# Kernel tuning notes

Measured on AMD Instinct MI355X. Metric: run time of the kernel, lower is better.

Reference implementation:

```python
"""One inference step of a Hymba-style hybrid decoder layer stack (DEPTH layers) serving two request groups
with the same weights.

Every layer: x += W_out( concat[ HGRN2 head group , differential-attention head group ] ) with both groups
reading ONE combined input projection of RMSNorm(x); then x += SwiGLU(RMSNorm(x)); final RMSNorm.

Inputs:
  x_prompt   (BATCH, SEQ, D_MODEL)          new sequences, positions 0..SEQ-1
  x_sample   (DEC_BATCH, DEC_SEQ, D_MODEL)  new tokens at positions PAST_LEN..PAST_LEN+DEC_SEQ-1
  cache_k    (DEPTH, N_PHYS, PAGE_SIZE, A_HEADS, 2, A_DK)  paged differential-attention keys (two maps)
  cache_v    (DEPTH, N_PHYS, PAGE_SIZE, A_HEADS, A_DV)     paged values
  state_hgrn (DEPTH, DEC_BATCH, R_HEADS, R_DK, R_DV)       HGRN2 recurrent matrix state
  page_table (DEC_BATCH, N_PAGES) int32, N_PAGES = PAST_LEN // PAGE_SIZE
  weights (see setup_inputs)
Output tuple:
  (y_prompt  (BATCH, SEQ, D_MODEL),
   y_sample  (DEC_BATCH, DEC_SEQ, D_MODEL),
   k_prompt  (DEPTH, BATCH, SEQ, A_HEADS, 2, A_DK),
   v_prompt  (DEPTH, BATCH, SEQ, A_HEADS, A_DV),
   s_prompt  (DEPTH, BATCH, R_HEADS, R_DK, R_DV),
   k_sample  (DEPTH, DEC_BATCH, DEC_SEQ, A_HEADS, 2, A_DK),
   v_sample  (DEPTH, DEC_BATCH, DEC_SEQ, A_HEADS, A_DV),
   s_sample  (DEPTH, DEC_BATCH, R_HEADS, R_DK, R_DV))
"""
import math
import jax, jax.numpy as jnp
from jax import lax
import numpy as np

D_MODEL = 1024
BATCH = 2
SEQ = 8192
DEPTH = 1
DEC_BATCH = 128
DEC_SEQ = 1
PAST_LEN = 2048
PAGE_SIZE = 128

MIX_WIDTH = D_MODEL
R_WIDTH = MIX_WIDTH // 2
A_WIDTH = MIX_WIDTH - R_WIDTH
R_EXPAND = 128
R_HEADS = R_WIDTH // R_EXPAND
R_DK = R_EXPAND
R_DV = R_WIDTH // R_HEADS
A_HEADS = 4
A_DV = A_WIDTH // A_HEADS
A_DK = A_DV // 2
D_FF = -(-8 * D_MODEL // (3 * 256)) * 256
CHUNK = 64
Q_BLOCK = 128
EPS = 1e-6
PROJ_SIZES = (R_HEADS * R_DK, R_HEADS * R_DK, R_WIDTH, R_WIDTH,
              2 * A_HEADS * A_DK, 2 * A_HEADS * A_DK, A_WIDTH)
D_IN = sum(PROJ_SIZES)


def rmsnorm(x, g):
    xf = x.astype(jnp.float32)
    y = xf * lax.rsqrt(jnp.mean(xf * xf, axis=-1, keepdims=True) + EPS)
    return (y * g.astype(jnp.float32)).astype(x.dtype)


def project(h, w_in_l, lb_l):
    """Combined input projection; columns partitioned among all head groups."""
    B, T, _ = h.shape
    p = jnp.einsum('btd,de->bte', h, w_in_l)
    offs = np.cumsum(PROJ_SIZES)[:-1].tolist()
    rq, rf, ri, rg, aq, ak, av = jnp.split(p, offs, axis=-1)
    f = lb_l + (1.0 - lb_l) * jax.nn.sigmoid(rf.astype(jnp.float32))
    logf = jnp.log(f).reshape(B, T, R_HEADS, R_DK)
    rk = (1.0 - f).reshape(B, T, R_HEADS, R_DK)
    rq = jax.nn.silu(rq.astype(jnp.float32)).reshape(B, T, R_HEADS, R_DK)
    rv = ri.astype(jnp.float32).reshape(B, T, R_HEADS, R_DV)
    aq = aq.reshape(B, T, A_HEADS, 2, A_DK)
    ak = ak.reshape(B, T, A_HEADS, 2, A_DK)
    av = av.reshape(B, T, A_HEADS, A_DV)
    return rq, rk, rv, logf, rg, aq, ak, av


def hgrn_chunked(q, k, v, logf, s0):
    """Chunkwise exact form of S_t = diag(f_t) S_{t-1} + k_t v_t^T, o_t = S_t^T q_t.
    q,k,logf: (B,T,H,DK) f32; v: (B,T,H,DV); s0: (B,H,DK,DV)."""
    B, T, H, DK = q.shape
    DV = v.shape[-1]
    n = T // CHUNK

    def to_chunks(a):
        return a.reshape(B, n, CHUNK, H, a.shape[-1]).transpose(1, 0, 3, 2, 4)

    causal = jnp.tril(jnp.ones((CHUNK, CHUNK), dtype=bool))[:, :, None]

    def step(S, blk):
        qb, kb, vb, gb = blk
        b = jnp.cumsum(gb, axis=2)
        o_inter = jnp.einsum('bhtk,bhkv->bhtv', qb * jnp.exp(b), S)
        rel = b[:, :, :, None, :] - b[:, :, None, :, :]
        decay = jnp.exp(jnp.where(causal, rel, -jnp.inf))
        A = jnp.einsum('bhtk,bhsk,bhtsk->bhts', qb, kb, decay)
        o = o_inter + jnp.einsum('bhts,bhsv->bhtv', A, vb)
        b_last = b[:, :, -1:, :]
        S_new = jnp.exp(b_last[:, :, 0, :])[..., None] * S + jnp.einsum(
            'bhsk,bhsv->bhkv', kb * jnp.exp(b_last - b), vb)
        return S_new, o

    S_fin, o = lax.scan(step, s0, (to_chunks(q), to_chunks(k), to_chunks(v), to_chunks(logf)))
    o = o.transpose(1, 0, 3, 2, 4).reshape(B, T, H, DV)
    return o, S_fin


def hgrn_recurrent(q, k, v, logf, s0):
    """Per-token form of the same recurrence, continuing from carried state s0."""
    def step(S, xs):
        qt, kt, vt, gt = xs
        S = jnp.exp(gt)[..., None] * S + kt[..., None] * vt[..., None, :]
        return S, jnp.einsum('bhk,bhkv->bhv', qt, S)

    S_fin, o = lax.scan(step, s0, (q.swapaxes(0, 1), k.swapaxes(0, 1),
                                   v.swapaxes(0, 1), logf.swapaxes(0, 1)))
    return o.swapaxes(0, 1), S_fin


def diff_attend(q, k, v, q_pos, lam, lam_init, subln_l):
    """Differential attention (NoPE). q (B,Q,H,2,DK), k (B,K,H,2,DK), v (B,K,H,DV); key j at position j."""
    s = jnp.einsum('bqhmd,bkhmd->bhmqk', q.astype(jnp.float32), k.astype(jnp.float32)) * (A_DK ** -0.5)
    mask = jnp.arange(k.shape[1])[None, :] <= q_pos[:, None]
    p = jax.nn.softmax(jnp.where(mask, s, -jnp.inf), axis=-1)
    attn = p[:, :, 0] - lam * p[:, :, 1]
    o = jnp.einsum('bhqk,bkhv->bqhv', attn, v.astype(jnp.float32))
    return rmsnorm(o, subln_l) * (1.0 - lam_init)


def diff_prompt(aq, ak, av, lam, lam_init, subln_l):
    B, T = aq.shape[:2]
    nb = T // Q_BLOCK
    qb = aq.reshape(B, nb, Q_BLOCK, A_HEADS, 2, A_DK).transpose(1, 0, 2, 3, 4, 5)
    pos = jnp.arange(T).reshape(nb, Q_BLOCK)
    o = lax.map(lambda a: diff_attend(a[0], ak, av, a[1], lam, lam_init, subln_l), (qb, pos))
    return o.transpose(1, 0, 2, 3, 4).reshape(B, T, A_HEADS, A_DV)


def diff_sample(aq, ak, av, cache_k_l, cache_v_l, page_table, lam, lam_init, subln_l):
    DB, T = aq.shape[:2]
    past = page_table.shape[1] * PAGE_SIZE
    k_past = cache_k_l[page_table].reshape(DB, past, A_HEADS, 2, A_DK)
    v_past = cache_v_l[page_table].reshape(DB, past, A_HEADS, A_DV)
    k = jnp.concatenate([k_past.astype(ak.dtype), ak], axis=1)
    v = jnp.concatenate([v_past.astype(av.dtype), av], axis=1)
    q_pos = past + jnp.arange(T)
    return diff_attend(aq, k, v, q_pos, lam, lam_init, subln_l)


def merge(o_r, g, o_a, r_gnorm_l, w_out_l, dtype):
    B, T = o_r.shape[:2]
    o_r = rmsnorm(o_r, r_gnorm_l) * jax.nn.silu(g.astype(jnp.float32)).reshape(B, T, R_HEADS, R_DV)
    o = jnp.concatenate([o_r.reshape(B, T, R_WIDTH), o_a.reshape(B, T, A_WIDTH)], axis=-1).astype(dtype)
    return jnp.einsum('bte,ed->btd', o, w_out_l)


def swiglu(h, wg, wu, wd):
    return jnp.einsum('btf,fd->btd', jax.nn.silu(jnp.einsum('btd,df->btf', h, wg)) * jnp.einsum('btd,df->btf', h, wu), wd)


def setup_inputs(seed: int = 0) -> dict:
    key = jax.random.key(seed)
    ks = jax.random.split(key, 24)
    n_pages = PAST_LEN // PAGE_SIZE
    n_phys = (DEC_BATCH * n_pages * 5) // 4
    f32 = jnp.float32
    nrm = lambda k, shape, s: jax.random.normal(k, shape, f32) * s
    x_prompt = nrm(ks[0], (BATCH, SEQ, D_MODEL), 1.0)
    x_sample = nrm(ks[1], (DEC_BATCH, DEC_SEQ, D_MODEL), 1.0)
    cache_k = nrm(ks[2], (DEPTH, n_phys, PAGE_SIZE, A_HEADS, 2, A_DK), 1.0)
    cache_v = nrm(ks[3], (DEPTH, n_phys, PAGE_SIZE, A_HEADS, A_DV), 1.0)
    state_hgrn = nrm(ks[4], (DEPTH, DEC_BATCH, R_HEADS, R_DK, R_DV), 0.5)
    page_table = jax.random.permutation(ks[5], n_phys)[:DEC_BATCH * n_pages].reshape(DEC_BATCH, n_pages).astype(jnp.int32)
    return {
        "x_prompt": x_prompt,
        "x_sample": x_sample,
        "cache_k": cache_k,
        "cache_v": cache_v,
        "state_hgrn": state_hgrn,
        "page_table": page_table,
        "w_in": nrm(ks[6], (DEPTH, D_MODEL, D_IN), D_MODEL ** -0.5),
        "w_out": nrm(ks[7], (DEPTH, MIX_WIDTH, D_MODEL), MIX_WIDTH ** -0.5),
        "lb_param": nrm(ks[8], (DEPTH + 1, R_HEADS * R_DK), 0.1),
        "r_gnorm": 1.0 + nrm(ks[9], (DEPTH, R_DV), 0.02),
        "lam_q1": nrm(ks[10], (DEPTH, A_DK), 0.1),
        "lam_k1": nrm(ks[11], (DEPTH, A_DK), 0.1),
        "lam_q2": nrm(ks[12], (DEPTH, A_DK), 0.1),
        "lam_k2": nrm(ks[13], (DEPTH, A_DK), 0.1),
        "a_subln": 1.0 + nrm(ks[14], (DEPTH, A_DV), 0.02),
        "norm_mix": 1.0 + nrm(ks[15], (DEPTH, D_MODEL), 0.02),
        "norm_ffn": 1.0 + nrm(ks[16], (DEPTH, D_MODEL), 0.02),
        "w_gate": nrm(ks[17], (DEPTH, D_MODEL, D_FF), D_MODEL ** -0.5),
        "w_up": nrm(ks[18], (DEPTH, D_MODEL, D_FF), D_MODEL ** -0.5),
        "w_down": nrm(ks[19], (DEPTH, D_FF, D_MODEL), D_FF ** -0.5),
        "norm_final": 1.0 + nrm(ks[20], (D_MODEL,), 0.02),
    }


def reference(x_prompt, x_sample, cache_k, cache_v, state_hgrn, page_table, w_in, w_out, lb_param,
              r_gnorm, lam_q1, lam_k1, lam_q2, lam_k2, a_subln, norm_mix, norm_ffn, w_gate, w_up,
              w_down, norm_final):
    hp, hs = x_prompt, x_sample
    B = x_prompt.shape[0]
    lb_all = jnp.cumsum(jax.nn.softmax(lb_param.astype(jnp.float32), axis=0), axis=0)
    kp, vp, sp, kss, vss, sss = [], [], [], [], [], []
    for l in range(DEPTH):
        lam_init = 0.8 - 0.6 * math.exp(-0.3 * l)
        lam = (jnp.exp(jnp.sum(lam_q1[l].astype(jnp.float32) * lam_k1[l].astype(jnp.float32)))
               - jnp.exp(jnp.sum(lam_q2[l].astype(jnp.float32) * lam_k2[l].astype(jnp.float32))) + lam_init)
        rq, rk, rv, logf, rg, aq, ak, av = project(rmsnorm(hp, norm_mix[l]), w_in[l], lb_all[l])
        s0 = jnp.zeros((B, R_HEADS, R_DK, R_DV), jnp.float32)
        o_r, s_new = hgrn_chunked(rq, rk, rv, logf, s0)
        o_a = diff_prompt(aq, ak, av, lam, lam_init, a_subln[l])
        hp = hp + merge(o_r, rg, o_a, r_gnorm[l], w_out[l], hp.dtype)
        hp = hp + swiglu(rmsnorm(hp, norm_ffn[l]), w_gate[l], w_up[l], w_down[l])
        kp.append(ak); vp.append(av); sp.append(s_new)
        rq, rk, rv, logf, rg, aq, ak, av = project(rmsnorm(hs, norm_mix[l]), w_in[l], lb_all[l])
        o_r, s_new = hgrn_recurrent(rq, rk, rv, logf, state_hgrn[l].astype(jnp.float32))
        o_a = diff_sample(aq, ak, av, cache_k[l], cache_v[l], page_table, lam, lam_init, a_subln[l])
        hs = hs + merge(o_r, rg, o_a, r_gnorm[l], w_out[l], hs.dtype)
        hs = hs + swiglu(rmsnorm(hs, norm_ffn[l]), w_gate[l], w_up[l], w_down[l])
        kss.append(ak); vss.append(av); sss.append(s_new)
    y_prompt = rmsnorm(hp, norm_final)
    y_sample = rmsnorm(hs, norm_final)
    k_prompt = jnp.stack(kp)
    v_prompt = jnp.stack(vp)
    s_prompt = jnp.stack(sp)
    k_sample = jnp.stack(kss)
    v_sample = jnp.stack(vss)
    s_sample = jnp.stack(sss)
    return (y_prompt, y_sample, k_prompt, v_prompt, s_prompt, k_sample, v_sample, s_sample)
```

## Files before the change

### kernel.hip

```cpp
#include <hip/hip_runtime.h>
#include <hip/hip_bf16.h>
#include <cstdio>
#include <cstdint>

constexpr int DM = 1024, NBATCH = 2, SEQ = 8192, MP = NBATCH * SEQ, MS = 128, MT = MP + MS;
constexpr int DIN = 3584, DFF = 2816, NGU = 2 * DFF;
constexpr int NPAGES = 16, PAGE = 128;
constexpr int CH = 64, NCH = SEQ / CH, NHU = NBATCH * 4 * NCH;
constexpr float EPS = 1e-6f;
constexpr float LOG2E = 1.4426950408889634f, LN2 = 0.6931471805599453f;
constexpr float LAM_INIT = 0.2f;

#define GAS __attribute__((address_space(1)))
#define LAS __attribute__((address_space(3)))
typedef unsigned short bf16;
typedef unsigned v4u __attribute__((ext_vector_type(4)));
typedef unsigned v2u __attribute__((ext_vector_type(2)));
typedef float f32x4 __attribute__((ext_vector_type(4)));
typedef float f32x16 __attribute__((ext_vector_type(16)));
typedef short bf16x8 __attribute__((ext_vector_type(8)));
typedef GAS unsigned gu32;
#define RLX_AGENT __ATOMIC_RELAXED, __HIP_MEMORY_SCOPE_AGENT
#define LDS_WAIT() asm volatile("s_waitcnt lgkmcnt(0)" ::: "memory")
#define VM_WAIT() asm volatile("s_waitcnt vmcnt(0)" ::: "memory")
// ... 196 lines not shown
    for (;;) {
        const bool has_next = S.next(ui + 1, nxt);
        const char* nA = has_next ? (const char*)g.A + (size_t)nxt.pm * tstep : cA; const char* nB = has_next ? (const char*)g.Bt + (size_t)nxt.pn * tstep : cB;
        for (int t = 0; t < nt; t += 2) {
            const bool last = (t == nt - 2);
            const char* a1 = cA + (size_t)(t + 1) * kstep;
            const char* a2 = last ? nA : cA + (size_t)(t + 2) * kstep; const char* b2 = last ? nB : cB + (size_t)(t + 2) * kstep;
            const char* a3 = a2 + kstep; const char* b3 = b2 + kstep;
            if (last && has_next) S.a_ready(nxt);
            if constexpr (SP2) {
            PG8_LDB(B0, 0, 0); PG8_LDB(B1, 0, 1); PG8_SCHED; PG8_LDA(At, 0, 0); PG8_STAGE(PG8_SA(1, 1), a1 + hstep, voffA);
            PG8_WAIT_V(8); PG8_WAIT_L(0); PG8_BAR; PG8_MMA(0, 0, At, B0); PG8_MMA(0, 1, At, B1); PG8_BAR; PG8_SCHED;
            PG8_LDA(At, 0, 1); PG8_STAGE(PG8_SB(0, 0), b2, voffB); PG8_STAGE(PG8_SB(0, 1), b2 + hstep, voffB); PG8_STAGE(PG8_SA(0, 0), a2, voffA);
            PG8_WAIT_V(8); PG8_WAIT_L(0); PG8_BAR; PG8_MMA(1, 0, At, B0); PG8_MMA(1, 1, At, B1); PG8_BAR; PG8_SCHED;
            PG8_LDB(B0, 1, 0); PG8_LDB(B1, 1, 1); PG8_SCHED; PG8_LDA(At, 1, 0); PG8_STAGE(PG8_SA(0, 1), a2 + hstep, voffA);
            PG8_WAIT_V(8); PG8_WAIT_L(0); PG8_BAR; PG8_MMA(0, 0, At, B0); PG8_MMA(0, 1, At, B1); PG8_BAR; PG8_SCHED;
            PG8_LDA(At, 1, 1); PG8_STAGE(PG8_SB(1, 0), b3, voffB); PG8_STAGE(PG8_SB(1, 1), b3 + hstep, voffB); PG8_STAGE(PG8_SA(1, 0), a3, voffA);
            PG8_WAIT_V(8); PG8_WAIT_L(0); PG8_BAR; PG8_MMA(1, 0, At, B0); PG8_MMA(1, 1, At, B1); PG8_BAR; PG8_SCHED;
            } else {
            PG8_LDB(B0, 0, 0); PG8_SCHED; PG8_LDA(At, 0, 0); PG8_STAGE(PG8_SA(1, 1), a1 + hstep, voffA);
            PG8_WAIT_L(8); PG8_BAR; PG8_WAIT_L(0); PG8_MMA(0, 0, At, B0); PG8_BAR; PG8_SCHED;
            PG8_LDB(B1, 0, 1); PG8_STAGE(PG8_SB(0, 0), b2, voffB);
            PG8_BAR; PG8_WAIT_L(0); PG8_MMA(0, 1, At, B1); PG8_BAR;
            PG8_LDA(At, 0, 1); PG8_STAGE(PG8_SA(0, 0), a2, voffA);
            PG8_BAR; PG8_WAIT_L(0); PG8_MMA(1, 0, At, B0); PG8_BAR; PG8_SCHED;
            PG8_STAGE(PG8_SB(0, 1), b2 + hstep, voffB);
            PG8_WAIT_V(6); PG8_BAR; PG8_MMA(1, 1, At, B1); PG8_BAR;
            PG8_LDB(B0, 1, 0); PG8_SCHED; PG8_LDA(At, 1, 0); PG8_STAGE(PG8_SA(0, 1), a2 + hstep, voffA);
            PG8_WAIT_L(8); PG8_BAR; PG8_WAIT_L(0); PG8_MMA(0, 0, At, B0); PG8_BAR; PG8_SCHED;
            PG8_LDB(B1, 1, 1); PG8_STAGE(PG8_SB(1, 0), b3, voffB);
            PG8_BAR; PG8_WAIT_L(0); PG8_MMA(0, 1, At, B1); PG8_BAR;
            PG8_LDA(At, 1, 1); PG8_STAGE(PG8_SA(1, 0), a3, voffA);
            PG8_BAR; PG8_WAIT_L(0); PG8_MMA(1, 0, At, B0); PG8_BAR; PG8_SCHED;
            PG8_STAGE(PG8_SB(1, 1), b3 + hstep, voffB);
            PG8_WAIT_V(6); PG8_BAR; PG8_MMA(1, 1, At, B1); PG8_BAR;
            }
        }
        if constexpr (ALIGN_EPI) { if (wr == 0) PG8_BAR; }
        if constexpr (!Epi::AFTER_DRAIN) { E(acc, cur, wr, wc, fr, fq); S.done(cur); }
        if (!has_next) break;
#pragma unroll
        for (int a = 0; a < 2; ++a)
#pragma unroll
            for (int b = 0; b < 2; ++b)
#pragma unroll
                for (int m = 0; m < 4; ++m)
#pragma unroll
                    for (int n = 0; n < 2; ++n) acc[a][b][m][n] = (f32x4){0.f, 0.f, 0.f, 0.f};
        cur = nxt; cA = nA; cB = nB; ++ui;
        if constexpr (ALIGN_EPI) { if (wr == 1) PG8_BAR; }
    }
    PG8_WAIT_V(0);
    if constexpr (!ALIGN_EPI) { if (wr == 0) PG8_BAR; }
    PG8_BAR;
    if constexpr (Epi::AFTER_DRAIN) { E.fused(acc, cur, wr, wc, fr, fq, lds, wid, lane); S.done(cur); }
#undef PG8_SA
#undef PG8_SB
#undef PG8_STAGE
#undef PG8_LDA
#undef PG8_LDB
#undef PG8_MMA
#undef PG8_WAIT_V
#undef PG8_WAIT_L
#undef PG8_BAR
#undef PG8_SCHED
}
}
namespace att {
typedef short s16x4 __attribute__((ext_vector_type(4)));
constexpr int NW = 8, QBLK = 32, KVBLK = 64, QB = 128, D = 128, PITCH = 512, OPITCH = 1024;
constexpr int SHM_V = KVBLK * D * 2, SHM_K = KVBLK * D * 2;
constexpr int LDS_WS = 2 * SHM_V + 2 * SHM_K, LDS_XCH = LDS_WS + NW * 64 * 4, LDS_BYTES = LDS_XCH + 4 * 32 * 128 * 4;
constexpr float SCALE = 0.125f, THR = 8.f;
constexpr unsigned WBIG = 0x40000000u;
#define KSWZ(row, colB) ((row) * 256 + ((colB) ^ (((row) & 7) << 4)))
#define SBAR() __builtin_amdgcn_sched_barrier(0)
__device__ __forceinline__ int v_st(int k, int c) { const int kk = (k & ~0xC) | ((k & 4) << 1) | ((k & 8) >> 1); return ((kk >> 3) * 4 + (c >> 5)) * 512 + ((kk & 7) * 32 + (c & 31)) * 2; }
__device__ __forceinline__ int v_rd_base(int lane) { return ((lane & 3) << 3) | (((lane >> 2) & 3) << 6) | (((lane >> 4) & 1) << 5) | (((lane >> 5) & 1) << 8); }
constexpr int v_rd_off(int d0, int ks, int half) { return d0 * 512 + ks * 4096 + half * 2048; }
__device__ __forceinline__ int crow(int r, int hi) { return (r & 3) + 8 * (r >> 2) + 4 * hi; }
__device__ __forceinline__ unsigned cvtpk(float lo, float hi) { unsigned r; asm volatile("v_cvt_pk_bf16_f32 %0, %1, %2" : "=v"(r) : "v"(lo), "v"(hi)); return r; }
__device__ __forceinline__ bf16x8 load8(const bf16* p) { return *reinterpret_cast<const bf16x8*>(p); }
__device__ __forceinline__ void mask_tile(f32x16& p0, f32x16& p1, int dq, unsigned W) {
    const float NEG = -__builtin_inff();
#pragma unroll
    for (int r = 0; r < 16; ++r) {
        const int c = (r & 3) + 8 * (r >> 2);
        if ((unsigned)(dq - c) >= W) p0[r] = NEG;
        if ((unsigned)(dq - c - 32) >= W) p1[r] = NEG;
    }
}
__device__ __forceinline__ void partialSM(f32x16& p0, f32x16& p1, float& m_reg, float& mn, float& alpha) {
    float pmax = p0[0];
#pragma unroll
    for (int r = 1; r < 16; ++r) pmax = fmaxf(pmax, p0[r]);
#pragma unroll
    for (int r = 0; r < 16; ++r) pmax = fmaxf(pmax, p1[r]);
    { auto rr = __builtin_amdgcn_permlane32_swap(__float_as_uint(pmax), __float_as_uint(pmax), false, false);
      pmax = fmaxf(__uint_as_float(rr[0]), __uint_as_float(rr[1])); }
    constexpr float C2 = 1.4426950408889634f * SCALE;
    if (__builtin_expect(__all((pmax - m_reg) * SCALE <= THR), 1)) { mn = m_reg; alpha = 1.f; }
    else { mn = fmaxf(m_reg, pmax); alpha = __builtin_amdgcn_exp2f((m_reg - mn) * C2); m_reg = mn; }
    const float mnL = -mn * C2;
#pragma unroll
    for (int r = 0; r < 16; ++r) p0[r] = fmaf(p0[r], C2, mnL);
#pragma unroll
    for (int r = 0; r < 16; ++r) p1[r] = fmaf(p1[r], C2, mnL);
#pragma unroll
    for (int r = 0; r < 16; ++r) p0[r] = __builtin_amdgcn_exp2f(p0[r]);
}
__device__ __forceinline__ void finishSM(f32x16& p0, f32x16& p1, float alpha, float& l_reg, bf16x8& pa0, bf16x8& pa1, bf16x8& pa2, bf16x8& pa3) {
#pragma unroll
    for (int r = 0; r < 16; ++r) p1[r] = __builtin_amdgcn_exp2f(p1[r]);
    float ps = 0;
#pragma unroll
    for (int r = 0; r < 16; ++r) ps += p0[r];
#pragma unroll
    for (int r = 0; r < 16; ++r) ps += p1[r];
    { auto rr = __builtin_amdgcn_permlane32_swap(__float_as_uint(ps), __float_as_uint(ps), false, false);
      ps = __uint_as_float(rr[0]) + __uint_as_float(rr[1]); }
    l_reg = l_reg * alpha + ps;
#define PK4(P, B_, OUT) do { unsigned a0 = cvtpk(P[B_+0], P[B_+1]), a1 = cvtpk(P[B_+2], P[B_+3]);                          \
        unsigned b0 = cvtpk(P[B_+4], P[B_+5]), b1 = cvtpk(P[B_+6], P[B_+7]);                                             \
        auto r0 = __builtin_amdgcn_permlane32_swap(a0, b0, false, false); auto r1 = __builtin_amdgcn_permlane32_swap(a1, b1, false, false); \
        v4u w = {r0[0], r1[0], r0[1], r1[1]}; OUT = *reinterpret_cast<bf16x8*>(&w); } while (0)
    PK4(p0, 0, pa0); PK4(p0, 8, pa1); PK4(p1, 0, pa2); PK4(p1, 8, pa3);
#undef PK4
}
template <int KB>
__device__ __forceinline__ void qkt(f32x16& p0, f32x16& p1, const char* K_lds, int r32, int hi, const bf16x8* qr, int kcolB) {
    p0 = f32x16{}; p1 = f32x16{};
#pragma unroll
    for (int d0 = 0; d0 < 4; ++d0) { const char* a = K_lds + KB * SHM_K + KSWZ(r32, (d0 * 16 + hi * 8) * 2 + kcolB);
        bf16x8 b0 = *reinterpret_cast<const bf16x8*>(a);
        bf16x8 b1 = *reinterpret_cast<const bf16x8*>(a + 32 * 256);
        p0 = __builtin_amdgcn_mfma_f32_32x32x16_bf16(b0, qr[d0], p0, 0, 0, 0);
        p1 = __builtin_amdgcn_mfma_f32_32x32x16_bf16(b1, qr[d0], p1, 0, 0, 0); }
}
template <int VB>
__device__ __forceinline__ void pv_tile(f32x16* o, int vb0, bf16x8 pa0, bf16x8 pa1, bf16x8 pa2, bf16x8 pa3) {
#define TRRD(dst, off) asm volatile("ds_read_b64_tr_b16 %0, %1 offset:%2" : "=&v"(dst) : "v"(vb0), "i"(off) : "memory")
#define PV_D0(d0) do { s16x4 l0, l1, l2, l3, h0, h1, h2, h3; constexpr int b_ = VB * SHM_V + v_rd_off(d0, 0, 0);     \
        TRRD(l0, b_); TRRD(h0, b_ + 2048); TRRD(l1, b_ + 4096); TRRD(h1, b_ + 6144); TRRD(l2, b_ + 8192); TRRD(h2, b_ + 10240); TRRD(l3, b_ + 12288); TRRD(h3, b_ + 14336); \
        asm volatile("s_waitcnt lgkmcnt(0)" ::: "memory"); SBAR();                 \
        o[d0] = __builtin_amdgcn_mfma_f32_32x32x16_bf16(pa0, (bf16x8){l0[0], l0[1], l0[2], l0[3], h0[0], h0[1], h0[2], h0[3]}, o[d0], 0, 0, 0);   \
        o[d0] = __builtin_amdgcn_mfma_f32_32x32x16_bf16(pa1, (bf16x8){l1[0], l1[1], l1[2], l1[3], h1[0], h1[1], h1[2], h1[3]}, o[d0], 0, 0, 0);   \
        o[d0] = __builtin_amdgcn_mfma_f32_32x32x16_bf16(pa2, (bf16x8){l2[0], l2[1], l2[2], l2[3], h2[0], h2[1], h2[2], h2[3]}, o[d0], 0, 0, 0);   \
        o[d0] = __builtin_amdgcn_mfma_f32_32x32x16_bf16(pa3, (bf16x8){l3[0], l3[1], l3[2], l3[3], h3[0], h3[1], h3[2], h3[3]}, o[d0], 0, 0, 0); } while (0)
    PV_D0(0); PV_D0(1); PV_D0(2); PV_D0(3);
#undef PV_D0
#undef TRRD
}
struct BlockRef { const bf16* Q; const bf16* K; const bf16* V; bf16* O; int P0; };
struct Seam { bf16x8 qr[4]; bf16x8 st_v0, st_v1, st_k0, st_k1; };
struct Consts { float lam, oscale; const float* subln; };
#define AROW(p, k0, rr) ((p) + (size_t)((k0) + (rr)) * PITCH + sc)
#define VMW() asm volatile("s_waitcnt vmcnt(0)" ::: "memory")
#define VMWN(n) asm volatile("s_waitcnt vmcnt(%0)" :: "i"(n) : "memory")
#define SLOAD_H(Kp, Vp, k0) do { S.st_v0 = load8(AROW(Vp, k0, sr)); S.st_v1 = load8(AROW(Vp, k0, 32 + sr));              \
                         S.st_k0 = load8(AROW(Kp, k0, sr)); S.st_k1 = load8(AROW(Kp, k0, 32 + sr)); } while (0)
#define SWRITE_HK(bf) do { *(bf16x8*)(K_lds + (bf) * SHM_K + kws) = S.st_k0; *(bf16x8*)(K_lds + (bf) * SHM_K + kws + 32 * 256) = S.st_k1; } while (0)
#define SWRITE_HV(bf) do { *(bf16x8*)(V_lds + (bf) * SHM_V + vst0) = S.st_v0; *(bf16x8*)(V_lds + (bf) * SHM_V + vst1) = S.st_v1; } while (0)
#define SWRITE_H(bf) do { SWRITE_HV(bf); SWRITE_HK(bf); } while (0)
__device__ __forceinline__ void prime(const BlockRef& cur, char* lds, Seam& S) {
    const int tid = threadIdx.x, wid = __builtin_amdgcn_readfirstlane(tid >> 6), lane = tid & 63, r32 = lane & 31, hi = lane >> 5;
    const int mw = wid >> 2, wq = wid & 3;
    const int sr = tid >> 4, sc = (tid & 15) * 8, kws = KSWZ(sr, sc * 2); char* K_lds = lds + 2 * SHM_V;
#pragma unroll
    for (int d0 = 0; d0 < 4; ++d0) S.qr[d0] = load8(cur.Q + (size_t)(wq * QBLK + r32) * PITCH + mw * 64 + d0 * 16 + hi * 8);
    SLOAD_H(cur.K, cur.V, 0); VMW(); SWRITE_HK(0);
    __syncthreads();
}
__device__ __forceinline__ void block(const BlockRef& cur, const BlockRef& nxt, char* lds, Seam& S, const Consts& C) {
    const int tid = threadIdx.x, wid = __builtin_amdgcn_readfirstlane(tid >> 6), lane = tid & 63, r32 = lane & 31, hi = lane >> 5;
    const int mw = wid >> 2, wq = wid & 3;
    const int NT = cur.P0 / KVBLK + 2;
    const int qlo = cur.P0 + wq * QBLK, qm = qlo + r32 - 4 * hi;
    char* V_lds = lds; char* K_lds = lds + 2 * SHM_V;
    float* ws = (float*)(lds + LDS_WS) + wid * 64; float* li_l = ws, * al_l = ws + 32;
    float m_reg = -1e30f, l_reg = 0; f32x16 o[4] = {};
    const int sr = tid >> 4, sc = (tid & 15) * 8, vst0 = v_st(sr, sc), vst1 = v_st(32 + sr, sc), kws = KSWZ(sr, sc * 2);
    const int vb0 = (int)(uintptr_t)V_lds + v_rd_base(lane);
    const int kcolB = mw * 128;
    const bf16* Kh = cur.K; const bf16* Vh = cur.V;
#define RESC(a) do { if (__any((a) < 1.f)) { if (hi == 0) al_l[r32] = (a); asm volatile("s_waitcnt lgkmcnt(0)" ::: "memory");              \
                     for (int d_ = 0; d_ < 4; ++d_) for (int r = 0; r < 16; ++r) o[d_][r] *= al_l[crow(r, hi)]; } } while (0)
#define KBASE(t) ((t) * KVBLK)
#define MASKT(P0_, P1_, t) do { const int kb_ = KBASE(t); if (kb_ + KVBLK - 1 > qlo) mask_tile(P0_, P1_, qm - kb_, WBIG); } while (0)
    constexpr int NQL = 4;
#define SEAM_K0() do { VMWN(NQL); SWRITE_HK(0); SBAR(); } while (0)
    f32x16 pA0, pA1, pB0, pB1; float mnA, mnB, alA, alB; bf16x8 pa0, pa1, pa2, pa3;
    SWRITE_HV(0); SBAR();
    if (NT > 1) { SLOAD_H(Kh, Vh, KBASE(1)); }
    SBAR(); qkt<0>(pA0, pA1, K_lds, r32, hi, S.qr, kcolB);
    MASKT(pA0, pA1, 0); partialSM(pA0, pA1, m_reg, mnA, alA);
    if (NT > 1) { VMW(); SWRITE_H(1); }
    __syncthreads();
#define HALF_STEP(PX0, PX1, mnX, alX, PY0, PY1, alY, t, KB, VB, SB) do {                                                      \
        SBAR(); qkt<KB>(PX0, PX1, K_lds, r32, hi, S.qr, kcolB);                                                               \
        finishSM(PY0, PY1, alY, l_reg, pa0, pa1, pa2, pa3); SBAR();                                                           \
        if ((t) + 1 < NT) { SLOAD_H(Kh, Vh, KBASE((t) + 1)); SBAR(); }                                                        \
        pv_tile<VB>(o, vb0, pa0, pa1, pa2, pa3); MASKT(PX0, PX1, (t)); partialSM(PX0, PX1, m_reg, mnX, alX);                  \
        __syncthreads();                                                                                                      \
        if ((t) + 1 < NT) { VMW(); SWRITE_H(SB); }                                                                            \
        RESC(alX); __syncthreads(); } while (0)
    for (int t = 1; t + 1 < NT; t += 2) {
        HALF_STEP(pB0, pB1, mnB, alB, pA0, pA1, alA, t, 1, 0, 0);
        HALF_STEP(pA0, pA1, mnA, alA, pB0, pB1, alB, t + 1, 0, 1, 1);
    }
    const bool even = (NT & 1) == 0;
    if (even) { SBAR(); qkt<1>(pB0, pB1, K_lds, r32, hi, S.qr, kcolB); SBAR(); }
    SLOAD_H(nxt.K, nxt.V, 0); SBAR();
#pragma unroll
    for (int d0 = 0; d0 < 4; ++d0) S.qr[d0] = load8(nxt.Q + (size_t)(wq * QBLK + r32) * PITCH + mw * 64 + d0 * 16 + hi * 8);
    SBAR();
    finishSM(pA0, pA1, alA, l_reg, pa0, pa1, pa2, pa3); SBAR();
    pv_tile<0>(o, vb0, pa0, pa1, pa2, pa3);
    if (even) { MASKT(pB0, pB1, NT - 1); partialSM(pB0, pB1, m_reg, mnB, alB); __syncthreads(); RESC(alB);
        finishSM(pB0, pB1, alB, l_reg, pa0, pa1, pa2, pa3); SBAR(); pv_tile<1>(o, vb0, pa0, pa1, pa2, pa3); }
    SBAR(); SEAM_K0();
    int r32e = r32, hie = hi; asm volatile("" : "+v"(r32e), "+v"(hie));
    if (hie == 0) li_l[r32e] = l_reg; asm volatile("s_waitcnt lgkmcnt(0)" ::: "memory");
    float rli[16];
#pragma unroll
    for (int r = 0; r < 16; ++r) rli[r] = __builtin_amdgcn_rcpf(li_l[crow(r, hie)]);
    float* xch = (float*)(lds + LDS_XCH) + wq * (32 * 128);
    if (mw == 1) {
#pragma unroll
        for (int r = 0; r < 16; ++r) { const int orow = crow(r, hie);
#pragma unroll
            for (int d0 = 0; d0 < 4; ++d0) xch[orow * 128 + d0 * 32 + r32e] = o[d0][r] * rli[r]; }
    }
    __syncthreads();
    if (mw == 0) {
        bf16* Ow = cur.O + (size_t)(wq * QBLK) * OPITCH;
        float sub[4];
#pragma unroll
        for (int d0 = 0; d0 < 4; ++d0) sub[d0] = C.subln[d0 * 32 + r32e];
#pragma unroll
        for (int r = 0; r < 16; ++r) { const int orow = crow(r, hie); float a[4]; float ss = 0.f;
#pragma unroll
            for (int d0 = 0; d0 < 4; ++d0) { a[d0] = o[d0][r] * rli[r] - C.lam * xch[orow * 128 + d0 * 32 + r32e]; ss += a[d0] * a[d0]; }
#pragma unroll
            for (int ofs = 1; ofs < 32; ofs <<= 1) ss += __shfl_xor(ss, ofs);
            const float rs = __builtin_amdgcn_rsqf(ss * (1.0f / 128.0f) + EPS) * C.oscale;
#pragma unroll
            for (int d0 = 0; d0 < 4; ++d0) { const float v = a[d0] * rs * sub[d0]; const float vn = __shfl_xor(v, 1);
                if ((r32e & 1) == 0) *(unsigned*)(Ow + (size_t)orow * OPITCH + d0 * 32 + r32e) = cvtpk(v, vn); } }
    }
    __syncthreads();
#undef RESC
#undef KBASE
#undef MASKT
#undef SEAM_K0
#undef HALF_STEP
}
__device__ __forceinline__ BlockRef mkref(int L, int pass, const bf16* QA, const bf16* KA, const bf16* VA, bf16* MRG) {
    const int bh = L & 7, b = bh >> 2, h = bh & 3, y = L >> 3, qb = pass ? y : 63 - y;
    BlockRef r; r.P0 = qb * QB;
    r.Q = QA + ((size_t)b * SEQ + r.P0) * PITCH + h * 128; r.K = KA + (size_t)b * SEQ * PITCH + h * 128; r.V = VA + (size_t)b * SEQ * PITCH + h * 128;
    r.O = MRG + ((size_t)b * SEQ + r.P0) * OPITCH + 512 + h * 128;
    return r;
}
__device__ __forceinline__ void attn_phase(char* lds, const bf16* QA, const bf16* KA, const bf16* VA, bf16* MRG, const Consts& C, int G, int bx) {
    constexpr int total = 256;
    int L = bx; if (L >= total) return;
    int pass = 0;
    BlockRef cur = mkref(L, 0, QA, KA, VA, MRG);
    Seam S;
    prime(cur, lds, S);
    for (;;) {
        const bool more_pass = pass == 0, more_item = L + G < total, last = !more_pass && !more_item;
        int passn = pass + 1, Ln = L;
        if (!more_pass) { passn = 0; Ln = more_item ? L + G : L; }
        const BlockRef nxt = last ? cur : mkref(Ln, passn, QA, KA, VA, MRG);
        block(cur, nxt, lds, S, C);
        if (last) break;
        cur = nxt; pass = passn; L = Ln;
    }
}
#undef AROW
#undef VMW
#undef VMWN
#undef SLOAD_H
#undef SWRITE_HK
#undef SWRITE_HV
#undef SWRITE_H
#undef KSWZ
#undef SBAR
}
#define XB_TMO      128
#define XB_XCNT(j)  (256  + 64 * (j))
#define XB_XSUB(j)  (1280 + 64 * (j))
#define XB_XGEN(j)  (2304 + 64 * (j))
#define XB_TOP      3328
#define XB_TOPGEN   3392
#define XCD_BAR_WORDS 3456
#define XB_SPIN_CAP (1u << 18)

__device__ __forceinline__ unsigned xb_ld(unsigned* p)              { return __hip_atomic_load(p, __ATOMIC_RELAXED, __HIP_MEMORY_SCOPE_AGENT); }
__device__ __forceinline__ unsigned xb_add(unsigned* p, unsigned v) { return __hip_atomic_fetch_add(p, v, __ATOMIC_RELAXED, __HIP_MEMORY_SCOPE_AGENT); }
__device__ __forceinline__ unsigned xb_xcc_id() { return (unsigned)__builtin_amdgcn_s_getreg((3 << 11) | 20) & 0xFu; }
#define XB_SPIN(cond, bar) do { unsigned _sp = 0; while (cond) { __builtin_amdgcn_s_sleep(1); \
    if ((++_sp & 255u) == 0u) { if (xb_ld(&(bar)[XB_TMO])) break; if (_sp > XB_SPIN_CAP) { atomicAdd(&(bar)[XB_TMO], 1u); break; } } } } while (0)

struct XcdBarrier {
    unsigned* bar; unsigned x;
    volatile LAS unsigned* st;
};

__device__ __forceinline__ XcdBarrier xcd_barrier_post(unsigned* bar, volatile LAS unsigned* st) {
    XcdBarrier b; b.bar = bar; b.x = xb_xcc_id(); b.st = st;
    if (threadIdx.x == 0) (void)xb_add(&bar[XB_XCNT(b.x)], 1u);
    return b;
}
__device__ __forceinline__ void xcd_barrier_complete(unsigned* bar, unsigned x, unsigned& nloc, unsigned& nx) {
    const unsigned G = gridDim.x * gridDim.y * gridDim.z;
    unsigned sum, cnt, mine, sp = 0u;
    for (;;) {
        sum = 0u; cnt = 0u; mine = 0u;
#pragma unroll
        for (unsigned j = 0; j < 16; ++j) { const unsigned c = xb_ld(&bar[XB_XCNT(j)]); sum += c; cnt += (c > 0u) ? 1u : 0u; mine = (j == x) ? c : mine; }
        if (sum == G) break;
        __builtin_amdgcn_s_sleep(1);
        if ((++sp & 255u) == 0u) { if (xb_ld(&bar[XB_TMO])) break; if (sp > XB_SPIN_CAP) { atomicAdd(&bar[XB_TMO], 1u); break; } }
    }
    nloc = mine > 0u ? mine : 1u; nx = cnt > 0u ? cnt : 1u;
}

__device__ __forceinline__ void xcd_barrier(const XcdBarrier& b) {
    asm volatile("s_waitcnt vmcnt(0)" ::: "memory");
    __syncthreads();
    if (threadIdx.x == 0) {
        unsigned* bar = b.bar;
        __builtin_amdgcn_s_waitcnt(0);
        unsigned nloc = b.st[0], nx = b.st[1];
        if (nloc == 0u) { xcd_barrier_complete(bar, b.x, nloc, nx); b.st[0] = nloc; b.st[1] = nx; }
        const unsigned old = xb_add(&bar[XB_XSUB(b.x)], 1u);
        const unsigned gen = old / nloc;
        if (old + 1u == (gen + 1u) * nloc) {
            __builtin_amdgcn_fence(__ATOMIC_RELEASE, "agent");
            asm volatile("s_waitcnt vmcnt(0)" ::: "memory");
            const unsigned og = xb_add(&bar[XB_TOP], 1u);
            const unsigned tg = og / nx;
            if (og + 1u == (tg + 1u) * nx) xb_add(&bar[XB_TOPGEN], 1u);
            else XB_SPIN(xb_ld(&bar[XB_TOPGEN]) == tg, bar);
            __builtin_amdgcn_fence(__ATOMIC_ACQUIRE, "agent");
            xb_add(&bar[XB_XGEN(b.x)], 1u);
            asm volatile("s_waitcnt vmcnt(0)" ::: "memory");
        } else {
            XB_SPIN(xb_ld(&bar[XB_XGEN(b.x)]) == gen, bar);
            __builtin_amdgcn_fence(__ATOMIC_ACQUIRE, "agent");
            asm volatile("s_waitcnt vmcnt(0)" ::: "memory");
        }
    }
    __syncthreads();
}
constexpr int NWAVES = 8;
__device__ __forceinline__ f32x16 mfma32(bf16x8 a, bf16x8 b, f32x16 c) { return __builtin_amdgcn_mfma_f32_32x32x16_bf16(a, b, c, 0, 0, 0); }
__device__ __forceinline__ int crow32(int r, int hi) { return (r & 3) + 8 * (r >> 2) + 4 * hi; }
__device__ __forceinline__ f32x16 mm32(const unsigned char* A, int astr, const unsigned char* B, int bstr, int ksteps, int r, int hh) {
    f32x16 acc = {};
    for (int s = 0; s < ksteps; ++s) {
        const bf16x8 a = *(const bf16x8*)(A + r * astr + (16 * s + 8 * hh) * 2);
        const bf16x8 b = *(const bf16x8*)(B + r * bstr + (16 * s + 8 * hh) * 2);
        acc = mfma32(a, b, acc);
    }
    return acc;
}

template <int MODE>
__device__ __forceinline__ void p0_transpose_item(const float* W, int K, int N, bf16* WT, const float* kscale, float* scr, int item, int lane) {
    const int nblk = N / 32, kb = item / nblk, nb = item % nblk, k0 = 64 * kb, n0 = 32 * nb;
#pragma unroll 8
    for (int i = 0; i < 32; ++i) { const int kk = 2 * i + (lane >> 5); float w = W[(size_t)(k0 + kk) * N + n0 + (lane & 31)]; if (kscale) w *= kscale[k0 + kk]; scr[kk * 33 + (lane & 31)] = w; }
    LDS_WAIT(); asm volatile("" ::: "memory");
    const int c = lane & 7;
#pragma unroll
    for (int j = 0; j < 4; ++j) { const int n = (lane >> 3) + 8 * j; const float* s = scr + (8 * c) * 33 + n;
        v4u o; o.x = pk2(s[0 * 33], s[1 * 33]); o.y = pk2(s[2 * 33], s[3 * 33]); o.z = pk2(s[4 * 33], s[5 * 33]); o.w = pk2(s[6 * 33], s[7 * 33]);
        const int gn = n0 + n; const int drow = MODE == 0 ? gn : ((gn >> 2) * 8 + (gn & 3) + (MODE == 2 ? 4 : 0));
        *(v4u*)(WT + (size_t)drow * K + k0 + 8 * c) = o; }
    LDS_WAIT(); asm volatile("" ::: "memory");
}
__device__ __forceinline__ void rms_row_to_bf16(const float* xrow, const float* gain, bf16* orow, int lane) {
    const f32x4* xr = (const f32x4*)xrow + lane; const f32x4* gr = (const f32x4*)gain + lane;
    f32x4 v[4]; float s = 0.f;
#pragma unroll
    for (int j = 0; j < 4; ++j) { v[j] = xr[64 * j]; s += (v[j].x * v[j].x + v[j].y * v[j].y) + (v[j].z * v[j].z + v[j].w * v[j].w); }
    const float rstd = __builtin_amdgcn_rsqf(wave_sum(s) * (1.f / DM) + EPS);
    unsigned long long* o8 = (unsigned long long*)orow + lane;
#pragma unroll
    for (int j = 0; j < 4; ++j) { const f32x4 g = gr[64 * j]; o8[64 * j] = (unsigned long long)pk2(v[j].x * rstd * g.x, v[j].y * rstd * g.y) | ((unsigned long long)pk2(v[j].z * rstd * g.z, v[j].w * rstd * g.w) << 32); }
}
__device__ __forceinline__ void rms_row_inplace(float* xrow, const float* gain, int lane) {
    f32x4* xr = (f32x4*)xrow + lane; const f32x4* gr = (const f32x4*)gain + lane;
    f32x4 v[4]; float s = 0.f;
#pragma unroll
    for (int j = 0; j < 4; ++j) { v[j] = xr[64 * j]; s += (v[j].x * v[j].x + v[j].y * v[j].y) + (v[j].z * v[j].z + v[j].w * v[j].w); }
    const float rstd = __builtin_amdgcn_rsqf(wave_sum(s) * (1.f / DM) + EPS);
#pragma unroll
    for (int j = 0; j < 4; ++j) { const f32x4 g = gr[64 * j]; xr[64 * j] = v[j] * rstd * g; }
}

template <int KDIM>
__device__ __forceinline__ f32x4 mini_tile(const bf16* A, const bf16* Brow, int wave, int lane) {
    const bf16* ap = A + (size_t)(16 * wave + (lane & 15)) * KDIM + 8 * (lane >> 4);
    const bf16* bp = Brow + 8 * (lane >> 4);
    f32x4 acc = {0.f, 0.f, 0.f, 0.f};
#pragma unroll 8
    for (int k0 = 0; k0 < KDIM; k0 += 32) {
        const bf16x8 a = *(const bf16x8*)(ap + k0), b = *(const bf16x8*)(bp + k0);
        acc = __builtin_amdgcn_mfma_f32_16x16x32_bf16(a, b, acc, 0, 0, 0);
    }
    return acc;
}

namespace hg {
constexpr int QT_OFF = 0, KT_OFF = 64 * 272, KTT_OFF = KT_OFF + 64 * 272, VT_OFF = KTT_OFF + 128 * 144, AM_OFF = VT_OFF + 128 * 144, SEG_OFF = AM_OFF + 64 * 144, SCL_OFF = SEG_OFF + 2048;
__device__ __forceinline__ void h1_unit(unsigned char* lds, int u, const bf16* QS, const float* G, const bf16* VR, bf16* QBg, float* KVT, float* DEC, float* OI, int tid, int wave, int lane) {
    const int bh = u >> 7, c = u & 127, b = bh >> 2, h = bh & 3, row0 = b * SEQ + c * CH, colb = h * 128;
    const int col = tid & 127, seg = tid >> 7;
    unsigned char* QT = lds + QT_OFF; unsigned char* KT = lds + KT_OFF; unsigned char* KTT = lds + KTT_OFF; unsigned char* VT = lds + VT_OFF; unsigned char* AM = lds + AM_OFF;
    float* SEG = (float*)(lds + SEG_OFF); float* SCL = (float*)(lds + SCL_OFF);
    float cs[16]; unsigned short qs[16], vv[16];
    { const size_t base = (size_t)(row0 + seg * 16) * 512 + colb + col;
#pragma unroll
      for (int j = 0; j < 16; ++j) { cs[j] = G[base + (size_t)j * 512]; qs[j] = QS[base + (size_t)j * 512]; vv[j] = VR[base + (size_t)j * 512]; } }
    float gk[16];
#pragma unroll
    for (int j = 0; j < 16; ++j) gk[j] = 1.0f - fexp(cs[j]);
#pragma unroll
    for (int j = 1; j < 16; ++j) cs[j] += cs[j - 1];
    SEG[seg * 128 + col] = cs[15];
    __syncthreads();
    const float t0 = SEG[col], t1 = SEG[128 + col], t2 = SEG[256 + col], t3 = SEG[384 + col];
    const float pre = (seg > 0 ? t0 : 0.f) + (seg > 1 ? t1 : 0.f) + (seg > 2 ? t2 : 0.f);
    const float bref = t0 + t1, blast = (t0 + t1) + (t2 + t3);
    if (seg == 0) { DEC[(size_t)u * 128 + col] = fexp(blast); SCL[col] = fexp(blast - bref); }
    unsigned ktp[8], vtp[8];
// ... 410 lines not shown
```

Measured before the change: 1.273 ms.

## Skew K/V prefetch so K runs one tile ahead of V in attention pipeline

Reworks the K/V global-to-LDS staging in the prompt differential-attention block loop so K tiles are loaded two steps ahead and V one step ahead. The explicit vmcnt waits are removed, and the prefetch for the next block is folded into the final tail. The aim is to hide global load latency behind MFMA work and drop the serialized wait-then-write seams. The code now assumes NT is always even (the odd path was removed), and it relies on implicit waits before the LDS writes, which is a correctness and ordering risk.

Result: no change. 1.259 ms (-1.1%).

```diff
diff --git a/kernel.hip b/kernel.hip
--- a/kernel.hip
+++ b/kernel.hip
@@ -372,23 +372,22 @@
 #undef TRRD
 }
 struct BlockRef { const bf16* Q; const bf16* K; const bf16* V; bf16* O; int P0; };
-struct Seam { bf16x8 qr[4]; bf16x8 st_v0, st_v1, st_k0, st_k1; };
+struct Seam { bf16x8 qr[4]; bf16x8 sv0, sv1, sk0, sk1; };
 struct Consts { float lam, oscale; const float* subln; };
 #define AROW(p, k0, rr) ((p) + (size_t)((k0) + (rr)) * PITCH + sc)
-#define VMW() asm volatile("s_waitcnt vmcnt(0)" ::: "memory")
-#define VMWN(n) asm volatile("s_waitcnt vmcnt(%0)" :: "i"(n) : "memory")
-#define SLOAD_H(Kp, Vp, k0) do { S.st_v0 = load8(AROW(Vp, k0, sr)); S.st_v1 = load8(AROW(Vp, k0, 32 + sr));              \
-                         S.st_k0 = load8(AROW(Kp, k0, sr)); S.st_k1 = load8(AROW(Kp, k0, 32 + sr)); } while (0)
-#define SWRITE_HK(bf) do { *(bf16x8*)(K_lds + (bf) * SHM_K + kws) = S.st_k0; *(bf16x8*)(K_lds + (bf) * SHM_K + kws + 32 * 256) = S.st_k1; } while (0)
-#define SWRITE_HV(bf) do { *(bf16x8*)(V_lds + (bf) * SHM_V + vst0) = S.st_v0; *(bf16x8*)(V_lds + (bf) * SHM_V + vst1) = S.st_v1; } while (0)
-#define SWRITE_H(bf) do { SWRITE_HV(bf); SWRITE_HK(bf); } while (0)
+#define LOADK(Kp, kb) do { S.sk0 = load8(AROW(Kp, kb, sr)); S.sk1 = load8(AROW(Kp, kb, 32 + sr)); } while (0)
+#define LOADV(Vp, kb) do { S.sv0 = load8(AROW(Vp, kb, sr)); S.sv1 = load8(AROW(Vp, kb, 32 + sr)); } while (0)
+#define WRITEK(bf) do { *(bf16x8*)(K_lds + (bf) * SHM_K + kws) = S.sk0; *(bf16x8*)(K_lds + (bf) * SHM_K + kws + 32 * 256) = S.sk1; } while (0)
+#define WRITEV(bf) do { *(bf16x8*)(V_lds + (bf) * SHM_V + vst0) = S.sv0; *(bf16x8*)(V_lds + (bf) * SHM_V + vst1) = S.sv1; } while (0)
 __device__ __forceinline__ void prime(const BlockRef& cur, char* lds, Seam& S) {
     const int tid = threadIdx.x, wid = __builtin_amdgcn_readfirstlane(tid >> 6), lane = tid & 63, r32 = lane & 31, hi = lane >> 5;
     const int mw = wid >> 2, wq = wid & 3;
     const int sr = tid >> 4, sc = (tid & 15) * 8, kws = KSWZ(sr, sc * 2); char* K_lds = lds + 2 * SHM_V;
+    LOADK(cur.K, 0);
 #pragma unroll
     for (int d0 = 0; d0 < 4; ++d0) S.qr[d0] = load8(cur.Q + (size_t)(wq * QBLK + r32) * PITCH + mw * 64 + d0 * 16 + hi * 8);
-    SLOAD_H(cur.K, cur.V, 0); VMW(); SWRITE_HK(0);
+    WRITEK(0); SBAR();
+    LOADK(cur.K, KVBLK); LOADV(cur.V, 0);
     __syncthreads();
 }
 __device__ __forceinline__ void block(const BlockRef& cur, const BlockRef& nxt, char* lds, Seam& S, const Consts& C) {
@@ -407,38 +406,39 @@
                      for (int d_ = 0; d_ < 4; ++d_) for (int r = 0; r < 16; ++r) o[d_][r] *= al_l[crow(r, hi)]; } } while (0)
 #define KBASE(t) ((t) * KVBLK)
 #define MASKT(P0_, P1_, t) do { const int kb_ = KBASE(t); if (kb_ + KVBLK - 1 > qlo) mask_tile(P0_, P1_, qm - kb_, WBIG); } while (0)
-    constexpr int NQL = 4;
-#define SEAM_K0() do { VMWN(NQL); SWRITE_HK(0); SBAR(); } while (0)
     f32x16 pA0, pA1, pB0, pB1; float mnA, mnB, alA, alB; bf16x8 pa0, pa1, pa2, pa3;
-    SWRITE_HV(0); SBAR();
-    if (NT > 1) { SLOAD_H(Kh, Vh, KBASE(1)); }
     SBAR(); qkt<0>(pA0, pA1, K_lds, r32, hi, S.qr, kcolB);
     MASKT(pA0, pA1, 0); partialSM(pA0, pA1, m_reg, mnA, alA);
-    if (NT > 1) { VMW(); SWRITE_H(1); }
-    __syncthreads();
-#define HALF_STEP(PX0, PX1, mnX, alX, PY0, PY1, alY, t, KB, VB, SB) do {                                                      \
+    WRITEK(1); WRITEV(0); SBAR();
+    if (2 < NT) LOADK(Kh, KBASE(2));
+    LOADV(Vh, KBASE(1));
+    __syncthreads();
+#define HALF_STEP(PX0, PX1, mnX, alX, PY0, PY1, alY, t, KB, VB) do {                                                          \
         SBAR(); qkt<KB>(PX0, PX1, K_lds, r32, hi, S.qr, kcolB);                                                               \
         finishSM(PY0, PY1, alY, l_reg, pa0, pa1, pa2, pa3); SBAR();                                                           \
-        if ((t) + 1 < NT) { SLOAD_H(Kh, Vh, KBASE((t) + 1)); SBAR(); }                                                        \
         pv_tile<VB>(o, vb0, pa0, pa1, pa2, pa3); MASKT(PX0, PX1, (t)); partialSM(PX0, PX1, m_reg, mnX, alX);                  \
         __syncthreads();                                                                                                      \
-        if ((t) + 1 < NT) { VMW(); SWRITE_H(SB); }                                                                            \
+        WRITEK(VB); WRITEV(KB); SBAR();                                                                                       \
+        if ((t) + 2 < NT) LOADK(Kh, KBASE((t) + 2));                                                                          \
+        LOADV(Vh, KBASE((t) + 1)); SBAR();                                                                                    \
         RESC(alX); __syncthreads(); } while (0)
     for (int t = 1; t + 1 < NT; t += 2) {
-        HALF_STEP(pB0, pB1, mnB, alB, pA0, pA1, alA, t, 1, 0, 0);
-        HALF_STEP(pA0, pA1, mnA, alA, pB0, pB1, alB, t + 1, 0, 1, 1);
-    }
-    const bool even = (NT & 1) == 0;
-    if (even) { SBAR(); qkt<1>(pB0, pB1, K_lds, r32, hi, S.qr, kcolB); SBAR(); }
-    SLOAD_H(nxt.K, nxt.V, 0); SBAR();
+        HALF_STEP(pB0, pB1, mnB, alB, pA0, pA1, alA, t, 1, 0);
+        HALF_STEP(pA0, pA1, mnA, alA, pB0, pB1, alB, t + 1, 0, 1);
+    }
+    SBAR(); qkt<1>(pB0, pB1, K_lds, r32, hi, S.qr, kcolB); SBAR();
+    LOADK(nxt.K, 0); SBAR();
 #pragma unroll
     for (int d0 = 0; d0 < 4; ++d0) S.qr[d0] = load8(nxt.Q + (size_t)(wq * QBLK + r32) * PITCH + mw * 64 + d0 * 16 + hi * 8);
     SBAR();
     finishSM(pA0, pA1, alA, l_reg, pa0, pa1, pa2, pa3); SBAR();
     pv_tile<0>(o, vb0, pa0, pa1, pa2, pa3);
-    if (even) { MASKT(pB0, pB1, NT - 1); partialSM(pB0, pB1, m_reg, mnB, alB); __syncthreads(); RESC(alB);
-        finishSM(pB0, pB1, alB, l_reg, pa0, pa1, pa2, pa3); SBAR(); pv_tile<1>(o, vb0, pa0, pa1, pa2, pa3); }
-    SBAR(); SEAM_K0();
+    MASKT(pB0, pB1, NT - 1); partialSM(pB0, pB1, m_reg, mnB, alB);
+    __syncthreads();
+    WRITEV(1); WRITEK(0); SBAR();
+    LOADK(nxt.K, KVBLK); LOADV(nxt.V, 0); SBAR();
+    RESC(alB); __syncthreads();
+    finishSM(pB0, pB1, alB, l_reg, pa0, pa1, pa2, pa3); SBAR(); pv_tile<1>(o, vb0, pa0, pa1, pa2, pa3);
     int r32e = r32, hie = hi; asm volatile("" : "+v"(r32e), "+v"(hie));
     if (hie == 0) li_l[r32e] = l_reg; asm volatile("s_waitcnt lgkmcnt(0)" ::: "memory");
     float rli[16];
@@ -472,7 +472,6 @@
 #undef RESC
 #undef KBASE
 #undef MASKT
-#undef SEAM_K0
 #undef HALF_STEP
 }
 __device__ __forceinline__ BlockRef mkref(int L, int pass, const bf16* QA, const bf16* KA, const bf16* VA, bf16* MRG) {
@@ -500,12 +499,10 @@
     }
 }
 #undef AROW
-#undef VMW
-#undef VMWN
-#undef SLOAD_H
-#undef SWRITE_HK
-#undef SWRITE_HV
-#undef SWRITE_H
+#undef LOADK
+#undef LOADV
+#undef WRITEK
+#undef WRITEV
 #undef KSWZ
 #undef SBAR
 }
```
